# Kernel optimization log

Measured on AMD Instinct MI355X. Metric: run time of the kernel, lower is better.

The kernel has to match this reference:

```python
import math
import jax, jax.numpy as jnp
from jax import lax


D_MODEL = 1024
BATCH = 4
SEQ = 8192
DEPTH = 4

N_MIXERS = 2
N_A = (DEPTH + 1) // 2
N_B = DEPTH // 2
A_HEADS = 16
A_QK_DIM = 64
A_V_DIM = 64
A_KV_RANK = 256
IDX_HEADS = 8
IDX_DIM = 64
TOPK_MAX = 256
A_SPLITS = [A_HEADS * A_QK_DIM,
            A_HEADS * A_QK_DIM + A_KV_RANK,
            A_HEADS * A_QK_DIM + A_KV_RANK + IDX_HEADS * IDX_DIM,
            A_HEADS * A_QK_DIM + A_KV_RANK + IDX_HEADS * IDX_DIM + IDX_DIM]
A_IN = A_SPLITS[-1] + IDX_HEADS
B_HEADS = 8
B_HEAD_DIM = 64
B_QK = 2 * B_HEADS * B_HEAD_DIM
B_IN = 3 * B_QK
REL_BUCKETS = 32
REL_MAX_DIST = 128
BIAS_HEADS = A_HEADS
D_FF = 4 * D_MODEL
Q_BLOCK = 128
LN_EPS = 1e-5
NEG = -1e30
DN_ALPHA = (2 * DEPTH) ** 0.25
DN_BETA = (8 * DEPTH) ** -0.25


def _layer_norm(x, g, b):
    xf = x.astype(jnp.float32)
    mu = jnp.mean(xf, -1, keepdims=True)
    var = jnp.mean(jnp.square(xf - mu), -1, keepdims=True)
    return ((xf - mu) * lax.rsqrt(var + LN_EPS)).astype(x.dtype) * g + b


def _rms_norm(x, g):
    xf = x.astype(jnp.float32)
    return (xf * lax.rsqrt(jnp.mean(xf * xf, -1, keepdims=True) + LN_EPS)).astype(x.dtype) * g


def _rel_bucket(dist):
    n = jnp.maximum(dist, 0)
    max_exact = REL_BUCKETS // 2
    nf = jnp.maximum(n, 1).astype(jnp.float32)
    large = max_exact + (jnp.log(nf / max_exact) / math.log(REL_MAX_DIST / max_exact)
                         * (REL_BUCKETS - max_exact)).astype(jnp.int32)
    large = jnp.minimum(large, REL_BUCKETS - 1)
    return jnp.where(n < max_exact, n, large)


def _to_blocks(a):
    B, S = a.shape[:2]
    return jnp.moveaxis(a.reshape(B, S // Q_BLOCK, Q_BLOCK, *a.shape[2:]), 1, 0)


def _from_blocks(a):
    nb, B, Q = a.shape[:3]
    return jnp.moveaxis(a, 0, 1).reshape(B, nb * Q, *a.shape[3:])


def _dsa_mixer(h, w_in, kv_norm, w_uk, w_uv, w_o, rel_bias):
    B, S, _ = h.shape
    topk = min(TOPK_MAX, S // 4)
    proj = h @ w_in
    q, ckv, iq, ik, iw = jnp.split(proj, A_SPLITS, axis=-1)
    q = q.reshape(B, S, A_HEADS, A_QK_DIM)
    ckv = _rms_norm(ckv, kv_norm)
    iq = iq.reshape(B, S, IDX_HEADS, IDX_DIM)
    iw = iw * (IDX_HEADS ** -0.5 * IDX_DIM ** -0.5)
    pos = jnp.arange(S, dtype=jnp.int32)

    def block(args):
        qb, iqb, iwb, tpos = args
        idx_logits = jnp.einsum('bqhd,bsd->bhqs', iqb, ik).astype(jnp.float32)
        score = jnp.einsum('bhqs,bqh->bqs', jax.nn.relu(idx_logits), iwb.astype(jnp.float32))
        causal = pos[None, :] <= tpos[:, None]
        score = jnp.where(causal[None], score, -jnp.inf)
        _, sel = lax.top_k(score, topk)
        valid = sel <= tpos[None, :, None]
        kv_sel = jax.vmap(lambda cb, ib: cb[ib])(ckv, sel)
        q_lat = jnp.einsum('bqhd,hdr->bqhr', qb, w_uk) * (A_QK_DIM ** -0.5)
        logits = jnp.einsum('bqhr,bqkr->bhqk', q_lat, kv_sel).astype(jnp.float32)
        bias = rel_bias[_rel_bucket(tpos[None, :, None] - sel)]
        logits = logits + jnp.transpose(bias, (0, 3, 1, 2))
        logits = jnp.where(valid[:, None], logits, NEG)
        p = jax.nn.softmax(logits, axis=-1).astype(h.dtype)
        o_lat = jnp.einsum('bhqk,bqkr->bqhr', p, kv_sel)
        return jnp.einsum('bqhr,hrd->bqhd', o_lat, w_uv)

    o = lax.map(block, (_to_blocks(q), _to_blocks(iq), _to_blocks(iw),
                        pos.reshape(S // Q_BLOCK, Q_BLOCK)))
    o = _from_blocks(o)
    return o.reshape(B, S, A_HEADS * A_V_DIM) @ w_o


def _diff_mixer(h, w_in, lam, subln_g, w_o, rel_bias, layer_idx):
    B, S, _ = h.shape
    lam_init = 0.8 - 0.6 * math.exp(-0.3 * layer_idx)
    proj = h @ w_in
    q, k, v = jnp.split(proj, 3, axis=-1)
    q = q.reshape(B, S, B_HEADS, 2, B_HEAD_DIM) * (B_HEAD_DIM ** -0.5)
    k = k.reshape(B, S, B_HEADS, 2, B_HEAD_DIM)
    v = v.reshape(B, S, B_HEADS, 2 * B_HEAD_DIM)
    lam_f = lam.astype(jnp.float32)
    lam_full = (jnp.exp(jnp.sum(lam_f[0] * lam_f[1])) - jnp.exp(jnp.sum(lam_f[2] * lam_f[3]))
                + lam_init)
    pos = jnp.arange(S, dtype=jnp.int32)

    def block(args):
        qb, tpos = args
        logits = jnp.einsum('bqhmd,bshmd->bhmqs', qb, k).astype(jnp.float32)
        bias = rel_bias[_rel_bucket(tpos[:, None] - pos[None, :])]
        bias = jnp.transpose(bias.reshape(Q_BLOCK, S, B_HEADS, 2), (2, 3, 0, 1))
        causal = pos[None, :] <= tpos[:, None]
        logits = jnp.where(causal, logits + bias, NEG)
        p = jax.nn.softmax(logits, axis=-1)
        a = p[:, :, 0] - lam_full * p[:, :, 1]
        return jnp.einsum('bhqs,bshe->bqhe', a.astype(h.dtype), v)

    o = _from_blocks(lax.map(block, (_to_blocks(q), pos.reshape(S // Q_BLOCK, Q_BLOCK))))
    o = _rms_norm(o, subln_g) * (1.0 - lam_init)
    return o.reshape(B, S, B_HEADS * 2 * B_HEAD_DIM) @ w_o


def _sqrelu_mlp(h, w1, w2):
    return jnp.square(jax.nn.relu(h @ w1)) @ w2


def setup_inputs(seed: int = 0) -> dict:
    key = jax.random.key(seed)
    ks = jax.random.split(key, 20)
    nrm = lambda k, shape, s: jax.random.normal(k, shape, jnp.float32) * s
    D = D_MODEL
    b_w_in = nrm(ks[10], (N_B, D, B_IN), D ** -0.5)
    b_w_in = b_w_in.at[..., 2 * B_QK:].multiply(DN_BETA)
    return {
        'x': nrm(ks[0], (BATCH, SEQ, D), 1.0),
        'c': nrm(ks[1], (BATCH, D), 1.0),
        'rel_bias': nrm(ks[2], (REL_BUCKETS, BIAS_HEADS), 0.5),
        'ada_w': nrm(ks[3], (DEPTH, D, 6 * D), 0.1 * D ** -0.5),
        'ada_b': nrm(ks[4], (DEPTH, 6 * D), 0.01),
        'ln_g': 1.0 + nrm(ks[5], (DEPTH, 2, D), 0.02),
        'ln_b': nrm(ks[6], (DEPTH, 2, D), 0.02),
        'a_w_in': nrm(ks[7], (N_A, D, A_IN), D ** -0.5),
        'a_kv_norm': 1.0 + nrm(ks[8], (N_A, A_KV_RANK), 0.02),
        'a_w_uk': nrm(ks[9], (N_A, A_HEADS, A_QK_DIM, A_KV_RANK), A_KV_RANK ** -0.5),
        'a_w_uv': nrm(ks[11], (N_A, A_HEADS, A_KV_RANK, A_V_DIM), DN_BETA * A_KV_RANK ** -0.5),
        'a_w_o': nrm(ks[12], (N_A, A_HEADS * A_V_DIM, D), DN_BETA * (A_HEADS * A_V_DIM) ** -0.5),
        'b_w_in': b_w_in,
        'b_lambda': nrm(ks[13], (N_B, 4, B_HEAD_DIM), 0.1),
        'b_subln': 1.0 + nrm(ks[14], (N_B, 2 * B_HEAD_DIM), 0.02),
        'b_w_o': nrm(ks[15], (N_B, B_QK, D), DN_BETA * B_QK ** -0.5),
        'mlp_w1': nrm(ks[16], (DEPTH, D, D_FF), D ** -0.5),
        'mlp_w2': nrm(ks[17], (DEPTH, D_FF, D), DN_BETA * D_FF ** -0.5),
    }


def reference(x, c, rel_bias, ada_w, ada_b, ln_g, ln_b,
              a_w_in, a_kv_norm, a_w_uk, a_w_uv, a_w_o,
              b_w_in, b_lambda, b_subln, b_w_o,
              mlp_w1, mlp_w2):
    mod = jnp.einsum('bd,lde->lbe', jax.nn.silu(c), ada_w) + ada_b[:, None]
    for i in range(DEPTH):
        sh_t, sc_t, g_t, sh_c, sc_c, g_c = [m[:, None] for m in jnp.split(mod[i], 6, axis=-1)]
        h = x * (1.0 + sc_t) + sh_t
        j = i // N_MIXERS
        if i % N_MIXERS == 0:
            y = _dsa_mixer(h, a_w_in[j], a_kv_norm[j], a_w_uk[j], a_w_uv[j], a_w_o[j], rel_bias)
        else:
            y = _diff_mixer(h, b_w_in[j], b_lambda[j], b_subln[j], b_w_o[j], rel_bias, i)
        x = _layer_norm(DN_ALPHA * x + (1.0 + g_t) * y, ln_g[i, 0], ln_b[i, 0])
        h = x * (1.0 + sc_c) + sh_c
        y = _sqrelu_mlp(h, mlp_w1[i], mlp_w2[i])
        x = _layer_norm(DN_ALPHA * x + (1.0 + g_c) * y, ln_g[i, 1], ln_b[i, 1])
    return x
```

## Files before the change

### kernel.hip

```cpp
#include <hip/hip_runtime.h>
#include <hip/hip_cooperative_groups.h>
#include <stdint.h>
#include <stdio.h>
namespace cg = cooperative_groups;

typedef unsigned short u16;
typedef short bf16x8 __attribute__((ext_vector_type(8)));
typedef short s16x4 __attribute__((ext_vector_type(4)));
typedef float f32x16 __attribute__((ext_vector_type(16)));
typedef float f32x4 __attribute__((ext_vector_type(4)));
typedef float f32x2 __attribute__((ext_vector_type(2)));
typedef __bf16 bf16x2_t __attribute__((ext_vector_type(2)));
typedef unsigned u32x4 __attribute__((ext_vector_type(4)));
typedef unsigned u32x2 __attribute__((ext_vector_type(2)));
typedef __attribute__((address_space(3))) s16x4* lds_s16x4_ptr;

#define DI __device__ __forceinline__
#ifndef PROBE_DUP
#define PROBE_DUP 0
#endif

constexpr int D = 1024, NBATCH = 4, S = 8192, T = NBATCH * S;
constexpr int A_INP = 2048;
constexpr float DN_ALPHA = 1.6817928305074292f;
// ... 69 lines not shown

DI void tconv_phase(const float* __restrict__ src, u16* __restrict__ dst, int batch, int R, int C, int Cpad, char* smem,
                    int bid, int nb) {
  float* tile = (float*)smem;
  const int tid = opq_tid();
  const int tr = R / 64, tc = Cpad / 64;
  const int ntiles = batch * tr * tc;
  for (int it0 = 0; it0 < ntiles; it0 += nb) {
    const int it = (it0 + bid < ntiles) ? it0 + bid : ntiles - 1;
    const int bi = it / (tr * tc);
    const int rem = it - bi * (tr * tc);
    const int ri = rem / tc, ci = rem - ri * tc;
    const float* s = src + (size_t)bi * R * C;
    u16* d = dst + (size_t)bi * Cpad * R;
    __syncthreads();
#pragma unroll
    for (int k = 0; k < 4; k++) {
      const int r = (tid >> 4) + 16 * k;
      const int cl = (tid & 15) * 4;
      const int cc = ci * 64 + cl;
      f32x4 v = {0.f, 0.f, 0.f, 0.f};
      if (cc < C) v = *(const f32x4*)(s + (size_t)(ri * 64 + r) * C + cc);
      tile[r * 65 + cl + 0] = v[0];
      tile[r * 65 + cl + 1] = v[1];
      tile[r * 65 + cl + 2] = v[2];
      tile[r * 65 + cl + 3] = v[3];
    }
    __syncthreads();
#pragma unroll
    for (int k = 0; k < 2; k++) {
      const int cl = (tid >> 3) + 32 * k;
      const int r8 = (tid & 7) * 8;
      u32x4 o;
      o[0] = pk2(tile[(r8 + 0) * 65 + cl], tile[(r8 + 1) * 65 + cl]);
      o[1] = pk2(tile[(r8 + 2) * 65 + cl], tile[(r8 + 3) * 65 + cl]);
      o[2] = pk2(tile[(r8 + 4) * 65 + cl], tile[(r8 + 5) * 65 + cl]);
      o[3] = pk2(tile[(r8 + 6) * 65 + cl], tile[(r8 + 7) * 65 + cl]);
      *(u32x4*)(d + (size_t)(ci * 64 + cl) * R + ri * 64 + r8) = o;
    }
  }
}

DI void mod_phase(const Params& p, float* mod, char* smem, int bid, int nb) {
  float* sc = (float*)smem;
  float* red = sc + 4096;
  const int tid = opq_tid(), lane = tid & 63, w = __builtin_amdgcn_readfirstlane(tid >> 6);
  __syncthreads();
  for (int i = tid; i < 4096; i += 256) {
    float v = p.c[i];
    sc[i] = v / (1.f + expf(-v));
  }
  __syncthreads();
  for (int it = bid; it < 4 * 384; it += nb) {
    const int l = it / 384, e0 = (it - l * 384) * 16;
    const int ds = lane >> 4, ec = lane & 15;
    const float* wp = p.ada_w + ((size_t)l * 1024 + w * 256 + ds) * 6144 + e0 + ec;
    float a0 = 0, a1 = 0, a2 = 0, a3 = 0;
#pragma unroll 16
    for (int d = 0; d < 64; d++) {
      float wv = wp[(size_t)(4 * d) * 6144];
      int dd = w * 256 + 4 * d + ds;
      a0 += sc[dd] * wv;
      a1 += sc[1024 + dd] * wv;
      a2 += sc[2048 + dd] * wv;
      a3 += sc[3072 + dd] * wv;
    }
    a0 += __shfl_xor(a0, 16); a0 += __shfl_xor(a0, 32);
    a1 += __shfl_xor(a1, 16); a1 += __shfl_xor(a1, 32);
    a2 += __shfl_xor(a2, 16); a2 += __shfl_xor(a2, 32);
    a3 += __shfl_xor(a3, 16); a3 += __shfl_xor(a3, 32);
    if (lane < 16) {
      red[(w * 4 + 0) * 16 + lane] = a0;
      red[(w * 4 + 1) * 16 + lane] = a1;
      red[(w * 4 + 2) * 16 + lane] = a2;
      red[(w * 4 + 3) * 16 + lane] = a3;
    }
    __syncthreads();
    if (tid < 64) {
      const int b = tid >> 4, e = tid & 15;
      float sm = red[(0 * 4 + b) * 16 + e] + red[(1 * 4 + b) * 16 + e] + red[(2 * 4 + b) * 16 + e] + red[(3 * 4 + b) * 16 + e] +
                 p.ada_b[l * 6144 + e0 + e];
      mod[((size_t)l * 4 + b) * 6144 + e0 + e] = sm;
    }
    __syncthreads();
  }
}

DI void h0_phase(const float* __restrict__ x, const float* __restrict__ mod0, u16* __restrict__ h, int bid, int nb) {
  const size_t n8 = (size_t)T * 1024 / 8;
  for (size_t i = (size_t)bid * 256 + opq_tid(); i < n8; i += (size_t)nb * 256) {
    const size_t e = i * 8;
    const int t = (int)(e >> 10), d = (int)(e & 1023), b = t >> 13;
    const float* m = mod0 + (size_t)b * 6144;
    f32x4 v0 = *(const f32x4*)(x + e), v1 = *(const f32x4*)(x + e + 4);
    f32x4 sh0 = *(const f32x4*)(m + d), sh1 = *(const f32x4*)(m + d + 4);
    f32x4 sc0 = *(const f32x4*)(m + 1024 + d), sc1 = *(const f32x4*)(m + 1024 + d + 4);
    v0 = v0 * (1.f + sc0) + sh0;
    v1 = v1 * (1.f + sc1) + sh1;
    u32x4 o;
    o[0] = pk2(v0[0], v0[1]);
    o[1] = pk2(v0[2], v0[3]);
    o[2] = pk2(v1[0], v1[1]);
    o[3] = pk2(v1[2], v1[3]);
    *(u32x4*)(h + e) = o;
  }
}

DI void ln_phase(float* z, const float* __restrict__ g, const float* __restrict__ bt, const float* modn, int sh_off,
                 u16* __restrict__ h, int bid, int nb) {
  const int tid = opq_tid(), lane = tid & 63, w = __builtin_amdgcn_readfirstlane(tid >> 6);
  for (int row = bid * 4 + w; row < T; row += nb * 4) {
    f32x4* zp = (f32x4*)(z + (size_t)row * 1024);
    f32x4 v[4];
#pragma unroll
    for (int c = 0; c < 4; c++) v[c] = zp[c * 64 + lane];
    float s = 0;
#pragma unroll
    for (int c = 0; c < 4; c++) s += v[c][0] + v[c][1] + v[c][2] + v[c][3];
    const float mu = wave_sum(s) * (1.f / 1024.f);
    float q = 0;
#pragma unroll
    for (int c = 0; c < 4; c++) {
      v[c] = v[c] - mu;
      q += v[c][0] * v[c][0] + v[c][1] * v[c][1] + v[c][2] * v[c][2] + v[c][3] * v[c][3];
    }
    const float rstd = rsqrtf(wave_sum(q) * (1.f / 1024.f) + LN_EPS);
    const int b = row >> 13;
#pragma unroll
    for (int c = 0; c < 4; c++) {
      const int d = c * 256 + lane * 4;
      f32x4 y = v[c] * rstd * *(const f32x4*)(g + d) + *(const f32x4*)(bt + d);
      zp[c * 64 + lane] = y;
      if (modn) {
        const float* m = modn + (size_t)b * 6144 + sh_off;
        f32x4 hv = y * (1.f + *(const f32x4*)(m + 1024 + d)) + *(const f32x4*)(m + d);
        u32x2 o;
        o[0] = pk2(hv[0], hv[1]);
        o[1] = pk2(hv[2], hv[3]);
        *(u32x2*)(h + (size_t)row * 1024 + d) = o;
      }
    }
  }
}

enum { EPI_AIN = 0, EPI_BIN = 1, EPI_RES = 2, EPI_SQRELU = 3 };
struct EpiArgs {
  u16 *o0, *o1, *o2;
  float *f0, *f1;
  const float* xin;
  const float* g;
};

template <int EPI>
DI void gemm_phase(const u16* __restrict__ A, const u16* __restrict__ Bt, int M, int N, int K, const EpiArgs& ea,
                   char* smem, int bid, int nb) {
  constexpr int MI = 4, BM = 64 * MI, BN = 256;
  u16* As = (u16*)smem;
  u16* Bs = As + BM * 72;
  const int tid = opq_tid8(), lane = tid & 63, w = __builtin_amdgcn_readfirstlane(tid >> 6), wm = w >> 2, wn = w & 3, l31 = lane & 31, lh = lane >> 5;
  const int ntn = N / BN, ntm = M / BM, nt = ntn * ntm, nk = K / 64;
  const int lr = tid >> 3, lc = (tid & 7) * 8;
  const int xcd = bid & 7, nbx = nb >> 3, cntx = (ntm >> 3) * ntn;
  (void)nt;
  for (int sq = bid >> 3; sq < cntx; sq += nbx) {
    const int tmx = sq / ntn, tn = sq - tmx * ntn;
    const int tm = tmx * 8 + xcd;
    const int m0 = tm * BM, n0 = tn * BN;
    f32x16 acc[MI][2];
#pragma unroll
    for (int i = 0; i < MI; i++)
#pragma unroll
      for (int j = 0; j < 2; j++)
#pragma unroll
        for (int r = 0; r < 16; r++) acc[i][j][r] = 0.f;
    u32x4 ra[4], rb[4];
    const u16* ap = A + (size_t)(m0 + lr) * K + lc;
    const u16* bp = Bt + (size_t)(n0 + lr) * K + lc;
#pragma unroll
    for (int i = 0; i < 4; i++) ra[i] = *(const u32x4*)(ap + (size_t)i * 64 * K);
#pragma unroll
    for (int i = 0; i < 4; i++) rb[i] = *(const u32x4*)(bp + (size_t)i * 64 * K);
    __syncthreads();
#pragma unroll
    for (int i = 0; i < 4; i++) *(u32x4*)&As[(lr + 64 * i) * 72 + lc] = ra[i];
#pragma unroll
    for (int i = 0; i < 4; i++) *(u32x4*)&Bs[(lr + 64 * i) * 72 + lc] = rb[i];
    __syncthreads();
    for (int kt = 0; kt < nk; kt++) {
      if (kt + 1 < nk) {
#pragma unroll
        for (int i = 0; i < 4; i++) ra[i] = *(const u32x4*)(ap + (size_t)i * 64 * K + (kt + 1) * 64);
#pragma unroll
        for (int i = 0; i < 4; i++) rb[i] = *(const u32x4*)(bp + (size_t)i * 64 * K + (kt + 1) * 64);
      }
#pragma unroll
      for (int ks = 0; ks < 4; ks++) {
        bf16x8 af[MI], b0, b1;
#pragma unroll
        for (int i = 0; i < MI; i++) af[i] = *(const bf16x8*)&As[(wm * 32 * MI + 32 * i + l31) * 72 + ks * 16 + lh * 8];
        b0 = *(const bf16x8*)&Bs[(wn * 64 + l31) * 72 + ks * 16 + lh * 8];
        b1 = *(const bf16x8*)&Bs[(wn * 64 + 32 + l31) * 72 + ks * 16 + lh * 8];
#pragma unroll
        for (int i = 0; i < MI; i++) {
          acc[i][0] = mfma32(b0, af[i], acc[i][0]);
          acc[i][1] = mfma32(b1, af[i], acc[i][1]);
        }
      }
      __syncthreads();
      if (kt + 1 < nk) {
#pragma unroll
        for (int i = 0; i < 4; i++) *(u32x4*)&As[(lr + 64 * i) * 72 + lc] = ra[i];
#pragma unroll
        for (int i = 0; i < 4; i++) *(u32x4*)&Bs[(lr + 64 * i) * 72 + lc] = rb[i];
        __syncthreads();
      }
    }
    const int bidx = m0 >> 13;
#pragma unroll
    for (int i = 0; i < MI; i++) {
      const int row = m0 + wm * 32 * MI + 32 * i + l31;
#pragma unroll
      for (int j = 0; j < 2; j++) {
#pragma unroll
        for (int r4 = 0; r4 < 4; r4++) {
          const int col = n0 + wn * 64 + 32 * j + 8 * r4 + 4 * lh;
          float v[4];
#pragma unroll
          for (int q = 0; q < 4; q++) v[q] = acc[i][j][4 * r4 + q];
          if (EPI == EPI_AIN) {
            if (col < 1024) {
              u32x2 o;
              o[0] = pk2(v[0], v[1]);
              o[1] = pk2(v[2], v[3]);
              *(u32x2*)(ea.o0 + (size_t)row * 1024 + col) = o;
            } else if (col < 1280) {
              *(f32x4*)(ea.f0 + (size_t)row * 256 + (col - 1024)) = (f32x4){v[0], v[1], v[2], v[3]};
            } else if (col < 1792) {
              u32x2 o;
              o[0] = pk2(v[0], v[1]);
              o[1] = pk2(v[2], v[3]);
              *(u32x2*)(ea.o1 + (size_t)row * 512 + (col - 1280)) = o;
            } else if (col < 1856) {
              const int d = col - 1792;
              const int sidx = row & 8191;
              const size_t off = (size_t)(row >> 13) * S * 64 +
                                 ((size_t)((sidx >> 5) * 4 + (d >> 4)) * 64 + 32 * ((d >> 3) & 1) + (sidx & 31)) * 8 + (d & 7);
              u32x2 o;
              o[0] = pk2(v[0], v[1]);
              o[1] = pk2(v[2], v[3]);
              *(u32x2*)(ea.o2 + off) = o;
            } else if (col < 1864) {
              const float sc = 0.044194173824159216f;
              *(f32x4*)(ea.f1 + (size_t)row * 8 + (col - 1856)) = (f32x4){v[0] * sc, v[1] * sc, v[2] * sc, v[3] * sc};
            }
          } else if (EPI == EPI_BIN) {
            if (col < 1024) {
              const float sc = 0.125f * LOG2E;
              u32x2 o;
              o[0] = pk2(v[0] * sc, v[1] * sc);
              o[1] = pk2(v[2] * sc, v[3] * sc);
              *(u32x2*)(ea.o0 + (size_t)row * 1024 + col) = o;
            } else if (col < 2048) {
              u32x2 o;
              o[0] = pk2(v[0], v[1]);
              o[1] = pk2(v[2], v[3]);
              *(u32x2*)(ea.o1 + (size_t)row * 1024 + (col - 1024)) = o;
            } else {
              const int cv = col - 2048;
#pragma unroll
              for (int q = 0; q < 4; q++) ea.o2[((size_t)bidx * 1024 + cv + q) * 8192 + (row & 8191)] = f2bf(v[q]);
            }
          } else if (EPI == EPI_RES) {
            const f32x4 gg = *(const f32x4*)(ea.g + (size_t)bidx * 6144 + col);
            const size_t o = (size_t)row * 1024 + col;
            const f32x4 xv = *(const f32x4*)(ea.xin + o);
            f32x4 r;
#pragma unroll
            for (int q = 0; q < 4; q++) r[q] = DN_ALPHA * xv[q] + (1.f + gg[q]) * v[q];
            *(f32x4*)(ea.f0 + o) = r;
          } else {
            float r[4];
#pragma unroll
            for (int q = 0; q < 4; q++) {
              r[q] = v[q] > 0.f ? v[q] : 0.f;
              r[q] = r[q] * r[q];
            }
            u32x2 o;
            o[0] = pk2(r[0], r[1]);
            o[1] = pk2(r[2], r[3]);
            *(u32x2*)(ea.o0 + (size_t)row * 4096 + col) = o;
          }
        }
      }
    }
  }
}

DI void ckvnorm_phase(const float* __restrict__ raw, const float* __restrict__ g, u16* __restrict__ outp, int bid,
                      int nb) {
  const int tid = opq_tid(), lane = tid & 63, w = __builtin_amdgcn_readfirstlane(tid >> 6);
  const f32x4 gg = *(const f32x4*)(g + lane * 4);
  for (int row = bid * 4 + w; row < T; row += nb * 4) {
    f32x4 v = *(const f32x4*)(raw + (size_t)row * 256 + lane * 4);
    float ss = v[0] * v[0] + v[1] * v[1] + v[2] * v[2] + v[3] * v[3];
    ss = wave_sum(ss);
    const float r = rsqrtf(ss * (1.f / 256.f) + LN_EPS);
    u32x2 o;
    o[0] = pk2(v[0] * r * gg[0], v[1] * r * gg[1]);
    o[1] = pk2(v[2] * r * gg[2], v[3] * r * gg[3]);
    *(u32x2*)(outp + (size_t)row * 256 + lane * 4) = o;
  }
}

DI unsigned mono_key(float s) {
  unsigned u = __float_as_uint(s);
  return (u & 0x80000000u) ? ~u : (u | 0x80000000u);
}
DI float mono_inv(unsigned k) {
  unsigned u = (k & 0x80000000u) ? (k & 0x7fffffffu) : ~k;
  return __uint_as_float(u);
}
DI float relu_i(float x) {
  int i = __float_as_int(x);
  return __int_as_float(i > 0 ? i : 0);
}
DI int wcount(bool f) { return __popcll(__ballot(f)); }

template <bool EXACT>
DI void compact4(float* vals, u16* idxs, int* cnt, int lane, float* thr_out) {
  constexpr int NPL = CAP / 64;
  unsigned key[4][NPL];
  int n[4];
#pragma unroll
  for (int q = 0; q < 4; q++) n[q] = cnt[q];
#pragma unroll
  for (int q = 0; q < 4; q++)
#pragma unroll
    for (int j = 0; j < NPL; j++) {
      const int e = j * 64 + lane;
      key[q][j] = (e < n[q]) ? mono_key(vals[q * CAP + e]) : 0u;
    }
  unsigned Tk[4] = {0u, 0u, 0u, 0u};
  constexpr int LOWBIT = EXACT ? 0 : 18;
#pragma unroll 1
  for (int bit = 31; bit >= LOWBIT; bit--) {
#pragma unroll
    for (int q = 0; q < 4; q++) {
      const unsigned cand = Tk[q] | (1u << bit);
      int c = 0;
#pragma unroll
      for (int j = 0; j < NPL; j++) c += wcount(key[q][j] >= cand);
      Tk[q] = (c >= TOPK) ? cand : Tk[q];
      if (q == 1) __builtin_amdgcn_sched_barrier(0);
    }
  }
  unsigned I[4] = {0xffffu, 0xffffu, 0xffffu, 0xffffu};
  if (EXACT) {
    unsigned ix[4][NPL];
    int need[4];
#pragma unroll
    for (int q = 0; q < 4; q++) {
      int cgt = 0;
#pragma unroll
      for (int j = 0; j < NPL; j++) {
        const int e = j * 64 + lane;
        ix[q][j] = (e < n[q]) ? (unsigned)idxs[q * CAP + e] : 0xffffu;
        cgt += wcount(key[q][j] > Tk[q]);
      }
      need[q] = TOPK - cgt;
      I[q] = 0u;
    }
#pragma unroll 1
    for (int bit = 13; bit >= 0; bit--) {
#pragma unroll
      for (int q = 0; q < 4; q++) {
        const unsigned cand = I[q] | (1u << bit);
        int c = 0;
#pragma unroll
        for (int j = 0; j < NPL; j++) c += wcount(key[q][j] == Tk[q] && ix[q][j] < cand);
        I[q] = (c < need[q]) ? cand : I[q];
        if (q == 1) __builtin_amdgcn_sched_barrier(0);
      }
    }
  }
  const unsigned long long lt = (1ull << lane) - 1ull;
#pragma unroll
  for (int q = 0; q < 4; q++) {
    if (n[q] > TOPK) {
      int base = 0;
#pragma unroll
      for (int j = 0; j < NPL; j++) {
        const int e = j * 64 + lane;
        const bool in = e < n[q];
        const float v = in ? vals[q * CAP + e] : 0.f;
        const unsigned ixv = in ? (unsigned)idxs[q * CAP + e] : 0xffffu;
        const bool keep = (key[q][j] > Tk[q]) || (key[q][j] == Tk[q] && ixv <= I[q]);
        const unsigned long long m = __ballot(keep);
        if (keep) {
          const int pos = base + __popcll(m & lt);
          vals[q * CAP + pos] = v;
          idxs[q * CAP + pos] = (u16)ixv;
        }
        base += __popcll(m);
      }
      if (lane == 0) cnt[q] = base;
      thr_out[q] = mono_inv(Tk[q]);
    }
  }
}

DI void indexer_phase(const u16* __restrict__ iq, const u16* __restrict__ ik, const float* __restrict__ iw,
                      u16* __restrict__ sel, char* smem, int bid, int nb) {
  constexpr int WBYTES = 4 * CAP * 4 + 4 * CAP * 2 + 64;
  const int tid = opq_tid(), lane = tid & 63, w = __builtin_amdgcn_readfirstlane(tid >> 6), l31 = lane & 31, u = lane >> 5;
  float* vals = (float*)(smem + w * WBYTES);
  u16* idxs = (u16*)(smem + w * WBYTES + 4 * CAP * 4);
  int* cnt = (int*)(smem + w * WBYTES + 4 * CAP * 4 + 4 * CAP * 2);
  const int nitems = NBATCH * (S / 16);
  const int nrounds = (nitems + nb - 1) / nb;
  __syncthreads();
  for (int rd = 0; rd < nrounds; rd++) {
    const int it = rd * nb + ((rd & 1) ? (nb - 1 - bid) : bid);
    if (it >= nitems) continue;
    const int b = it & 3, qg = (S / 16 - 1) - (it >> 2);
    const int t0 = qg * 16;
    const int tw = t0 + 4 * w;
    const size_t tb = (size_t)b * S;
    bf16x8 aq[4];
    {
      const int g = l31 >> 3, up = (l31 >> 2) & 1, j = l31 & 3;
      const int ql = 2 * up + (g >> 1), hd = 4 * (g & 1) + j;
      const u16* qp = iq + (tb + tw + ql) * 512 + hd * 64 + u * 8;
#pragma unroll
      for (int ks = 0; ks < 4; ks++) aq[ks] = *(const bf16x8*)(qp + ks * 16);
    }
    float wq[2][8];
#pragma unroll
    for (int qq = 0; qq < 2; qq++) {
      const float* wp = iw + (tb + tw + 2 * u + qq) * 8;
      f32x4 w0 = *(const f32x4*)wp, w1 = *(const f32x4*)(wp + 4);
#pragma unroll
      for (int h = 0; h < 4; h++) {
        wq[qq][h] = w0[h];
        wq[qq][4 + h] = w1[h];
      }
    }
    float thr[2] = {-INFINITY, -INFINITY};
    __builtin_amdgcn_wave_barrier();
// ... 456 lines not shown
          *(u32x2*)(o + (tb + t) * 1024 + h * 128 + e) = ov;
        }
    }
  }
}

#define XB_TMO      128
#define XB_XCNT(j)  (256  + 64 * (j))
#define XB_XSUB(j)  (1280 + 64 * (j))
#define XB_XGEN(j)  (2304 + 64 * (j))
#define XB_TOP      3328
#define XB_TOPGEN   3392
#define XCD_BAR_WORDS 3456
#define XB_SPIN_CAP (1u << 20)
#define LAS __attribute__((address_space(3)))
DI unsigned xb_ld(unsigned* p) { return __hip_atomic_load(p, __ATOMIC_RELAXED, __HIP_MEMORY_SCOPE_AGENT); }
DI unsigned xb_add(unsigned* p, unsigned v) { return __hip_atomic_fetch_add(p, v, __ATOMIC_RELAXED, __HIP_MEMORY_SCOPE_AGENT); }
DI unsigned xb_xcc_id() { return (unsigned)__builtin_amdgcn_s_getreg((3 << 11) | 20) & 0xFu; }
#define XB_SPIN(cond, bar) do { unsigned _sp = 0; while (cond) { __builtin_amdgcn_s_sleep(1); \
    if ((++_sp & 255u) == 0u) { if (xb_ld(&(bar)[XB_TMO])) break; if (_sp > XB_SPIN_CAP) { atomicAdd(&(bar)[XB_TMO], 1u); break; } } } } while (0)
struct XcdBarrier {
  unsigned* bar;
  unsigned x;
  volatile LAS unsigned* st;
};
DI XcdBarrier xcd_barrier_post(unsigned* bar, volatile LAS unsigned* st) {
  XcdBarrier b;
  b.bar = bar;
  b.x = xb_xcc_id();
  b.st = st;
  if (threadIdx.x == 0) (void)xb_add(&bar[XB_XCNT(b.x)], 1u);
  return b;
}
DI void xcd_barrier_complete(unsigned* bar, unsigned x, unsigned& nloc, unsigned& nx) {
  const unsigned G = gridDim.x * gridDim.y * gridDim.z;
  unsigned sum, cnt, mine, sp = 0u;
  for (;;) {
    sum = 0u; cnt = 0u; mine = 0u;
#pragma unroll
    for (unsigned j = 0; j < 16; ++j) {
      const unsigned c = xb_ld(&bar[XB_XCNT(j)]);
      sum += c;
      cnt += (c > 0u) ? 1u : 0u;
      mine = (j == x) ? c : mine;
    }
    if (sum == G) break;
    __builtin_amdgcn_s_sleep(1);
    if ((++sp & 255u) == 0u) { if (xb_ld(&bar[XB_TMO])) break; if (sp > XB_SPIN_CAP) { atomicAdd(&bar[XB_TMO], 1u); break; } }
  }
  nloc = mine > 0u ? mine : 1u;
  nx = cnt > 0u ? cnt : 1u;
}
DI void xcd_barrier(const XcdBarrier& b0) {
  asm volatile("s_waitcnt vmcnt(0)" ::: "memory");
  __syncthreads();
  if (threadIdx.x == 0) {
    XcdBarrier b = b0;
    b.x = __builtin_amdgcn_readfirstlane(xb_xcc_id());
    unsigned* bar = b.bar;
    asm volatile("" : "+s"(bar));
    __builtin_amdgcn_s_waitcnt(0);
    unsigned nloc = b.st[0], nx = b.st[1];
    if (nloc == 0u) { xcd_barrier_complete(bar, b.x, nloc, nx); b.st[0] = nloc; b.st[1] = nx; }
    const unsigned old = xb_add(&bar[XB_XSUB(b.x)], 1u);
    const unsigned gen = old / nloc;
    if (old + 1u == (gen + 1u) * nloc) {
      __builtin_amdgcn_fence(__ATOMIC_RELEASE, "agent");
      asm volatile("s_waitcnt vmcnt(0)" ::: "memory");
      const unsigned og = xb_add(&bar[XB_TOP], 1u);
      const unsigned tg = og / nx;
      if (og + 1u == (tg + 1u) * nx) xb_add(&bar[XB_TOPGEN], 1u);
      else XB_SPIN(xb_ld(&bar[XB_TOPGEN]) == tg, bar);
      __builtin_amdgcn_fence(__ATOMIC_ACQUIRE, "agent");
      xb_add(&bar[XB_XGEN(b.x)], 1u);
      asm volatile("s_waitcnt vmcnt(0)" ::: "memory");
    } else {
      XB_SPIN(xb_ld(&bar[XB_XGEN(b.x)]) == gen, bar);
      __builtin_amdgcn_fence(__ATOMIC_ACQUIRE, "agent");
      asm volatile("s_waitcnt vmcnt(0)" ::: "memory");
    }
  }
  __syncthreads();
}

#define DECL_WS_PTRS(ws) \
  u16* w_ain = (u16*)(ws + W_AIN); \
  u16* w_uk = (u16*)(ws + W_UK); \
  u16* w_uv = (u16*)(ws + W_UV); \
  u16* w_ao = (u16*)(ws + W_AO); \
  u16* w_bin = (u16*)(ws + W_BIN); \
  u16* w_bo = (u16*)(ws + W_BO); \
  u16* w_w1 = (u16*)(ws + W_W1); \
  u16* w_w2 = (u16*)(ws + W_W2); \
  float* mod = (float*)(ws + WS_MOD); \
  u16* hbuf = (u16*)(ws + WS_H); \
  char* big = ws + WS_BIG; \
  u16* qbuf = (u16*)(big + B_Q); \
  u16* iqbuf = (u16*)(big + B_IQ); \
  u16* ikbuf = (u16*)(big + B_IK); \
  float* iwbuf = (float*)(big + B_IW); \
  float* ckvraw = (float*)(big + B_CKVRAW); \
  u16* ckvn = (u16*)(big + B_CKVN); \
  u16* selbuf = (u16*)(big + B_SEL); \
  u16* kbuf = (u16*)(big + B_K); \
  u16* vtbuf = (u16*)(big + B_VT); \
  u16* obuf = (u16*)(big + B_O); \
  u16* hid = (u16*)big;

__global__ void __launch_bounds__(512, 2) hybrid_fwd(Params p) {
  __shared__ __attribute__((aligned(16))) char smem[2 * LDS_BYTES];
  cg::grid_group grid = cg::this_grid();
  const int bid = blockIdx.x, nb = gridDim.x;
  const int half = __builtin_amdgcn_readfirstlane((int)(threadIdx.x >> 8));
  const int vb = half * nb + bid, nvb = 2 * nb;
  char* smh = smem + half * LDS_BYTES;
  char* ws = p.ws;
  unsigned* bar = (unsigned*)(ws + WS_BAR);
  volatile LAS unsigned* xst = (volatile LAS unsigned*)(smem + 2 * LDS_BYTES - 16);
  if (threadIdx.x < 2) xst[threadIdx.x] = 0u;
  __syncthreads();
  const XcdBarrier xb = xcd_barrier_post(bar, xst);

  {
  DECL_WS_PTRS(ws)
  (void)qbuf; (void)iqbuf; (void)ikbuf; (void)iwbuf; (void)ckvraw; (void)ckvn; (void)selbuf; (void)kbuf; (void)vtbuf; (void)obuf; (void)hid;
  tconv_phase(p.a_w_in, w_ain, 2, 1024, 1864, A_INP, smh, vb, nvb);
  tconv_phase(p.a_w_uk, w_uk, 32, 64, 256, 256, smh, vb, nvb);
  tconv_phase(p.a_w_uv, w_uv, 32, 256, 64, 64, smh, vb, nvb);
  tconv_phase(p.a_w_o, w_ao, 2, 1024, 1024, 1024, smh, vb, nvb);
  tconv_phase(p.b_w_in, w_bin, 2, 1024, 3072, 3072, smh, vb, nvb);
  tconv_phase(p.b_w_o, w_bo, 2, 1024, 1024, 1024, smh, vb, nvb);
  tconv_phase(p.mlp_w1, w_w1, 4, 1024, 4096, 4096, smh, vb, nvb);
  tconv_phase(p.mlp_w2, w_w2, 4, 4096, 1024, 1024, smh, vb, nvb);
  mod_phase(p, mod, smh, vb, nvb);
  grid.sync();
  h0_phase(p.x, mod, hbuf, vb, nvb);
  xcd_barrier(xb);
  }

#pragma unroll 1
  for (int sl = 0; sl < 8; sl++) {
    char* wsl = p.ws;
    asm volatile("" : "+s"(wsl));
    DECL_WS_PTRS(wsl)
    const int i = sl >> 1, j = i >> 1;
    const float* modi = mod + (size_t)i * 4 * 6144;
    const u16* Ares;
    const u16* Wres;
    int Kres, goff;
    if ((sl & 1) == 0) {
      if ((i & 1) == 0) {
        EpiArgs ea{};
        ea.o0 = qbuf; ea.f0 = ckvraw; ea.o1 = iqbuf; ea.o2 = ikbuf; ea.f1 = iwbuf;
        for (int rep = 0; rep < (PROBE_DUP == 4 ? 2 : 1); rep++) gemm_phase<EPI_AIN>(hbuf, w_ain + (size_t)j * A_INP * 1024, T, A_INP, 1024, ea, smem, bid, nb);
        xcd_barrier(xb);
        ckvnorm_phase(ckvraw, p.a_kv_norm + j * 256, ckvn, vb, nvb);
        for (int rep = 0; rep < (PROBE_DUP == 2 ? 2 : 1); rep++) indexer_phase(iqbuf, ikbuf, iwbuf, selbuf, smh, vb, nvb);
        xcd_barrier(xb);
        for (int rep = 0; rep < (PROBE_DUP == 3 ? 2 : 1); rep++) sparse_phase(qbuf, ckvn, selbuf, w_uk + (size_t)j * 16 * 256 * 64, w_uv + (size_t)j * 16 * 256 * 64, p.rel_bias,
                     hbuf, obuf, smh, vb, nvb);
        xcd_barrier(xb);
        Wres = w_ao + (size_t)j * 1024 * 1024;
      } else {
        EpiArgs ea{};
        ea.o0 = qbuf; ea.o1 = kbuf; ea.o2 = vtbuf;
        for (int rep = 0; rep < (PROBE_DUP == 4 ? 2 : 1); rep++) gemm_phase<EPI_BIN>(hbuf, w_bin + (size_t)j * 3072 * 1024, T, 3072, 1024, ea, smem, bid, nb);
        xcd_barrier(xb);
        for (int rep = 0; rep < (PROBE_DUP == 1 ? 2 : 1); rep++) diffattn_phase(qbuf, kbuf, vtbuf, obuf, p.rel_bias, p.b_lambda + j * 256, p.b_subln + j * 128, i, smem, bid, nb);
        xcd_barrier(xb);
        Wres = w_bo + (size_t)j * 1024 * 1024;
      }
      Ares = obuf; Kres = 1024; goff = 2 * 1024;
    } else {
      EpiArgs ea{};
      ea.o0 = hid;
      for (int rep = 0; rep < (PROBE_DUP == 4 ? 2 : 1); rep++) gemm_phase<EPI_SQRELU>(hbuf, w_w1 + (size_t)i * 4096 * 1024, T, 4096, 1024, ea, smem, bid, nb);
      xcd_barrier(xb);
      Ares = hid; Wres = w_w2 + (size_t)i * 4096 * 1024; Kres = 4096; goff = 5 * 1024;
    }
    {
      EpiArgs ea{};
      ea.f0 = p.out;
      ea.xin = (sl == 0) ? p.x : (const float*)p.out;
      ea.g = modi + goff;
      gemm_phase<EPI_RES>(Ares, Wres, T, 1024, Kres, ea, smem, bid, nb);
    }
    xcd_barrier(xb);
    {
      const float* modn = ((sl & 1) == 0) ? modi : (i < 3 ? modi + 4 * 6144 : (const float*)nullptr);
      const int sh_off = ((sl & 1) == 0) ? 3 * 1024 : 0;
      ln_phase(p.out, p.ln_g + (size_t)(i * 2 + (sl & 1)) * 1024, p.ln_b + (size_t)(i * 2 + (sl & 1)) * 1024, modn, sh_off,
               hbuf, vb, nvb);
    }
    xcd_barrier(xb);
  }
}

extern "C" void kernel_launch(void* const* d_in, const int* in_sizes, int n_in, void* d_out, int out_size, void* d_ws,
                              size_t ws_size, hipStream_t stream) {
  static int grid_blocks = 0;
  if (!grid_blocks) {
    int dev = 0, cus = 0, per_cu = 0;
    hipGetDevice(&dev);
    hipDeviceGetAttribute(&cus, hipDeviceAttributeMultiprocessorCount, dev);
    hipOccupancyMaxActiveBlocksPerMultiprocessor(&per_cu, hybrid_fwd, 512, 0);
    (void)per_cu;
    grid_blocks = cus;
    if (grid_blocks > 256) grid_blocks = 256;
  }
  Params p{};
  p.x = (const float*)d_in[0];
  p.c = (const float*)d_in[1];
  p.rel_bias = (const float*)d_in[2];
  p.ada_w = (const float*)d_in[3];
  p.ada_b = (const float*)d_in[4];
  p.ln_g = (const float*)d_in[5];
  p.ln_b = (const float*)d_in[6];
  p.a_w_in = (const float*)d_in[7];
  p.a_kv_norm = (const float*)d_in[8];
  p.a_w_uk = (const float*)d_in[9];
  p.a_w_uv = (const float*)d_in[10];
  p.a_w_o = (const float*)d_in[11];
  p.b_w_in = (const float*)d_in[12];
  p.b_lambda = (const float*)d_in[13];
  p.b_subln = (const float*)d_in[14];
  p.b_w_o = (const float*)d_in[15];
  p.mlp_w1 = (const float*)d_in[16];
  p.mlp_w2 = (const float*)d_in[17];
  p.out = (float*)d_out;
  p.ws = (char*)d_ws;
  hipMemsetAsync((char*)d_ws + WS_BAR, 0, XCD_BAR_WORDS * 4, stream);
  void* args[] = {&p};
  hipError_t e = hipLaunchCooperativeKernel((void*)hybrid_fwd, dim3(grid_blocks), dim3(512), args, 0, stream);
  if (e != hipSuccess) fprintf(stderr, "cooperative launch failed: %s (grid %d)\n", hipGetErrorString(e), grid_blocks);
}
```

Baseline: 10.84 ms.

## Replace GEMM phases with 8-wave ping-pong pipelined GEMM using direct global-to-LDS loads

Adds a new GEMM phase that stages A and B tiles straight into swizzled LDS with global_load_lds, double-buffers two half-tiles per operand, and interleaves LDS reads, MFMA 16x16 bursts with raised priority, and barriers in a hand-scheduled ping-pong across wave groups. All four projection GEMMs (attention in-projections, MLP up and down/residual) now use it, and the epilogue is factored into a shared helper. The aim is to hide global and LDS latency behind matrix work and avoid the register round trip in tile loading. It relies on precise waitcnt and barrier counts and on K being a multiple of 128, so a wrong count would silently race.

```diff
diff --git a/kernel.hip b/kernel.hip
--- a/kernel.hip
+++ b/kernel.hip
@@ -245,6 +245,73 @@
 };
 
 template <int EPI>
+DI void epi_store4(const EpiArgs& ea, int row, int col, const float* v, int bidx) {
+  if (EPI == EPI_AIN) {
+    if (col < 1024) {
+      u32x2 o;
+      o[0] = pk2(v[0], v[1]);
+      o[1] = pk2(v[2], v[3]);
+      *(u32x2*)(ea.o0 + (size_t)row * 1024 + col) = o;
+    } else if (col < 1280) {
+      *(f32x4*)(ea.f0 + (size_t)row * 256 + (col - 1024)) = (f32x4){v[0], v[1], v[2], v[3]};
+    } else if (col < 1792) {
+      u32x2 o;
+      o[0] = pk2(v[0], v[1]);
+      o[1] = pk2(v[2], v[3]);
+      *(u32x2*)(ea.o1 + (size_t)row * 512 + (col - 1280)) = o;
+    } else if (col < 1856) {
+      const int d = col - 1792;
+      const int sidx = row & 8191;
+      const size_t off = (size_t)(row >> 13) * S * 64 +
+                         ((size_t)((sidx >> 5) * 4 + (d >> 4)) * 64 + 32 * ((d >> 3) & 1) + (sidx & 31)) * 8 + (d & 7);
+      u32x2 o;
+      o[0] = pk2(v[0], v[1]);
+      o[1] = pk2(v[2], v[3]);
+      *(u32x2*)(ea.o2 + off) = o;
+    } else if (col < 1864) {
+      const float sc = 0.044194173824159216f;
+      *(f32x4*)(ea.f1 + (size_t)row * 8 + (col - 1856)) = (f32x4){v[0] * sc, v[1] * sc, v[2] * sc, v[3] * sc};
+    }
+  } else if (EPI == EPI_BIN) {
+    if (col < 1024) {
+      const float sc = 0.125f * LOG2E;
+      u32x2 o;
+      o[0] = pk2(v[0] * sc, v[1] * sc);
+      o[1] = pk2(v[2] * sc, v[3] * sc);
+      *(u32x2*)(ea.o0 + (size_t)row * 1024 + col) = o;
+    } else if (col < 2048) {
+      u32x2 o;
+      o[0] = pk2(v[0], v[1]);
+      o[1] = pk2(v[2], v[3]);
+      *(u32x2*)(ea.o1 + (size_t)row * 1024 + (col - 1024)) = o;
+    } else {
+      const int cv = col - 2048;
+#pragma unroll
+      for (int q = 0; q < 4; q++) ea.o2[((size_t)bidx * 1024 + cv + q) * 8192 + (row & 8191)] = f2bf(v[q]);
+    }
+  } else if (EPI == EPI_RES) {
+    const f32x4 gg = *(const f32x4*)(ea.g + (size_t)bidx * 6144 + col);
+    const size_t o = (size_t)row * 1024 + col;
+    const f32x4 xv = *(const f32x4*)(ea.xin + o);
+    f32x4 r;
+#pragma unroll
+    for (int q = 0; q < 4; q++) r[q] = DN_ALPHA * xv[q] + (1.f + gg[q]) * v[q];
+    *(f32x4*)(ea.f0 + o) = r;
+  } else {
+    float r[4];
+#pragma unroll
+    for (int q = 0; q < 4; q++) {
+      r[q] = v[q] > 0.f ? v[q] : 0.f;
+      r[q] = r[q] * r[q];
+    }
+    u32x2 o;
+    o[0] = pk2(r[0], r[1]);
+    o[1] = pk2(r[2], r[3]);
+    *(u32x2*)(ea.o0 + (size_t)row * 4096 + col) = o;
+  }
+}
+
+template <int EPI>
 DI void gemm_phase(const u16* __restrict__ A, const u16* __restrict__ Bt, int M, int N, int K, const EpiArgs& ea,
                    char* smem, int bid, int nb) {
   constexpr int MI = 4, BM = 64 * MI, BN = 256;
@@ -320,73 +387,151 @@
           float v[4];
 #pragma unroll
           for (int q = 0; q < 4; q++) v[q] = acc[i][j][4 * r4 + q];
-          if (EPI == EPI_AIN) {
-            if (col < 1024) {
-              u32x2 o;
-              o[0] = pk2(v[0], v[1]);
-              o[1] = pk2(v[2], v[3]);
-              *(u32x2*)(ea.o0 + (size_t)row * 1024 + col) = o;
-            } else if (col < 1280) {
-              *(f32x4*)(ea.f0 + (size_t)row * 256 + (col - 1024)) = (f32x4){v[0], v[1], v[2], v[3]};
-            } else if (col < 1792) {
-              u32x2 o;
-              o[0] = pk2(v[0], v[1]);
-              o[1] = pk2(v[2], v[3]);
-              *(u32x2*)(ea.o1 + (size_t)row * 512 + (col - 1280)) = o;
-            } else if (col < 1856) {
-              const int d = col - 1792;
-              const int sidx = row & 8191;
-              const size_t off = (size_t)(row >> 13) * S * 64 +
-                                 ((size_t)((sidx >> 5) * 4 + (d >> 4)) * 64 + 32 * ((d >> 3) & 1) + (sidx & 31)) * 8 + (d & 7);
-              u32x2 o;
-              o[0] = pk2(v[0], v[1]);
-              o[1] = pk2(v[2], v[3]);
-              *(u32x2*)(ea.o2 + off) = o;
-            } else if (col < 1864) {
-              const float sc = 0.044194173824159216f;
-              *(f32x4*)(ea.f1 + (size_t)row * 8 + (col - 1856)) = (f32x4){v[0] * sc, v[1] * sc, v[2] * sc, v[3] * sc};
-            }
-          } else if (EPI == EPI_BIN) {
-            if (col < 1024) {
-              const float sc = 0.125f * LOG2E;
-              u32x2 o;
-              o[0] = pk2(v[0] * sc, v[1] * sc);
-              o[1] = pk2(v[2] * sc, v[3] * sc);
-              *(u32x2*)(ea.o0 + (size_t)row * 1024 + col) = o;
-            } else if (col < 2048) {
-              u32x2 o;
-              o[0] = pk2(v[0], v[1]);
-              o[1] = pk2(v[2], v[3]);
-              *(u32x2*)(ea.o1 + (size_t)row * 1024 + (col - 1024)) = o;
-            } else {
-              const int cv = col - 2048;
-#pragma unroll
-              for (int q = 0; q < 4; q++) ea.o2[((size_t)bidx * 1024 + cv + q) * 8192 + (row & 8191)] = f2bf(v[q]);
-            }
-          } else if (EPI == EPI_RES) {
-            const f32x4 gg = *(const f32x4*)(ea.g + (size_t)bidx * 6144 + col);
-            const size_t o = (size_t)row * 1024 + col;
-            const f32x4 xv = *(const f32x4*)(ea.xin + o);
-            f32x4 r;
-#pragma unroll
-            for (int q = 0; q < 4; q++) r[q] = DN_ALPHA * xv[q] + (1.f + gg[q]) * v[q];
-            *(f32x4*)(ea.f0 + o) = r;
-          } else {
-            float r[4];
-#pragma unroll
-            for (int q = 0; q < 4; q++) {
-              r[q] = v[q] > 0.f ? v[q] : 0.f;
-              r[q] = r[q] * r[q];
-            }
-            u32x2 o;
-            o[0] = pk2(r[0], r[1]);
-            o[1] = pk2(r[2], r[3]);
-            *(u32x2*)(ea.o0 + (size_t)row * 4096 + col) = o;
+          epi_store4<EPI>(ea, row, col, v, bidx);
+        }
+      }
+    }
+  }
+}
+
+DI int g8_lds_byte(int r, int c) {
+  int st = (r >> 4) * 2 + (c >> 5), rr = r & 15, cc = c & 31, ob = rr * 64 + cc * 2;
+  return st * 1024 + (ob ^ (((ob >> 9) & 1) << 5));
+}
+DI void g8_stage_rc(int b, int& R, int& C) {
+  int st = b / 1024, sb = b % 1024, swz = sb ^ (((sb >> 9) & 1) << 5);
+  R = (st >> 1) * 16 + swz / 64;
+  C = (st & 1) * 32 + (swz % 64) / 2;
+}
+typedef __attribute__((address_space(3))) unsigned* lds_u32_ptr;
+
+template <int EPI>
+DI void gemm8p_phase(const u16* __restrict__ A, const u16* __restrict__ Bt, int M, int N, int K, const EpiArgs& ea,
+                     char* smem, int bid, int nb) {
+  constexpr int BK = 64, HALF = 128, HT = HALF * BK;
+  u16* shm = (u16*)smem;
+  const int tid = opq_tid8(), lane = tid & 63, wid = __builtin_amdgcn_readfirstlane(tid >> 6);
+  const int wr = wid >> 2, wc = wid & 3, fr = lane & 15, fq = lane >> 4;
+#define G8_SA(b, h) (shm + ((b) * 2 + (h)) * HT)
+#define G8_SB(b, h) (shm + (4 + (b) * 2 + (h)) * HT)
+  int g8o0, g8o1;
+  {
+    int r_, c_;
+    g8_stage_rc(tid * 16, r_, c_);
+    g8o0 = r_ * K + c_;
+    g8_stage_rc(tid * 16 + 8192, r_, c_);
+    g8o1 = r_ * K + c_;
+  }
+#define G8_STAGE(P, BASE, br, kt)                                                                                   \
+  do {                                                                                                               \
+    const u16* _gp = BASE + (size_t)(br) * K + (size_t)(kt) * BK;                                                    \
+    asm volatile("" : "+s"(_gp));                \
+    __builtin_amdgcn_global_load_lds((const unsigned*)(_gp + (unsigned)g8o0), (lds_u32_ptr)((char*)(P) + tid * 16), 16, 0, 0);        \
+    __builtin_amdgcn_global_load_lds((const unsigned*)(_gp + (unsigned)g8o1), (lds_u32_ptr)((char*)(P) + tid * 16 + 8192), 16, 0, 0); \
+  } while (0)
+  const int g8lane = (fr * 64 + fq * 16) ^ ((fr & 8) << 2);
+  const char* g8a = smem + g8lane + wr * 8192;
+  const char* g8b = smem + 4 * HT * 2 + g8lane + wc * 4096;
+#define G8_LDA(dst, b, h)                                                                                            \
+  _Pragma("unroll") for (int m = 0; m < 4; ++m) _Pragma("unroll") for (int k = 0; k < 2; ++k)                        \
+      dst[m][k] = *reinterpret_cast<const bf16x8*>(g8a + ((b) * 2 + (h)) * (HT * 2) + m * 2048 + k * 1024)
+#define G8_LDB(dst, b, h)                                                                                            \
+  _Pragma("unroll") for (int n = 0; n < 2; ++n) _Pragma("unroll") for (int k = 0; k < 2; ++k)                        \
+      dst[n][k] = *reinterpret_cast<const bf16x8*>(g8b + ((b) * 2 + (h)) * (HT * 2) + n * 2048 + k * 1024)
+#define G8_MMA(ai, bj, At_, Bt_)                                                                                     \
+  do {                                                                                                               \
+    __builtin_amdgcn_s_setprio(1);                                                                                   \
+    _Pragma("unroll") for (int m = 0; m < 4; ++m) _Pragma("unroll") for (int n = 0; n < 2; ++n)                      \
+        _Pragma("unroll") for (int k = 0; k < 2; ++k)                                                                \
+            acc[ai][bj][m][n] = mfma16(Bt_[n][k], At_[m][k], acc[ai][bj][m][n]);                                     \
+    __builtin_amdgcn_s_setprio(0);                                                                                   \
+  } while (0)
+#define G8_WAIT_V(n) asm volatile("s_waitcnt vmcnt(" #n ")" ::: "memory")
+#define G8_WAIT_L(n) asm volatile("s_waitcnt lgkmcnt(" #n ")" ::: "memory")
+#define G8_BAR __builtin_amdgcn_s_barrier()
+#define G8_SCHED __builtin_amdgcn_sched_barrier(0)
+  const int ntn = N / 256, ntm = M / 256, nt = K / BK;
+  const int xcd = bid & 7, nbx = nb >> 3, cntx = (ntm >> 3) * ntn;
+  for (int sq = bid >> 3; sq < cntx; sq += nbx) {
+    const int tmx = sq / ntn, tn = sq - tmx * ntn;
+    const int tm = tmx * 8 + xcd;
+    const int brow = tm * 256, bcol = tn * 256;
+    f32x4 acc[2][2][4][2];
+#pragma unroll
+    for (int a_ = 0; a_ < 2; a_++)
+#pragma unroll
+      for (int b_ = 0; b_ < 2; b_++)
+#pragma unroll
+        for (int m = 0; m < 4; m++)
+#pragma unroll
+          for (int n = 0; n < 2; n++) acc[a_][b_][m][n] = (f32x4){0.f, 0.f, 0.f, 0.f};
+    bf16x8 At[4][2], B0[2][2], B1[2][2];
+    asm volatile("s_waitcnt vmcnt(0) lgkmcnt(0)" ::: "memory");
+    __syncthreads();
+    G8_STAGE(G8_SB(0, 0), Bt, bcol, 0); G8_STAGE(G8_SA(0, 0), A, brow, 0);
+    G8_STAGE(G8_SB(0, 1), Bt, bcol + HALF, 0); G8_STAGE(G8_SA(0, 1), A, brow + HALF, 0);
+    if (wr == 1) G8_BAR;
+    G8_WAIT_V(4); G8_BAR;
+    G8_STAGE(G8_SB(1, 0), Bt, bcol, 1); G8_STAGE(G8_SA(1, 0), A, brow, 1); G8_STAGE(G8_SB(1, 1), Bt, bcol + HALF, 1);
+    G8_WAIT_V(6); G8_BAR;
+    for (int t = 0; t < nt - 2; t += 2) {
+      G8_LDB(B0, 0, 0); G8_SCHED; G8_LDA(At, 0, 0); G8_STAGE(G8_SA(1, 1), A, brow + HALF, t + 1);
+      G8_WAIT_L(8); G8_BAR; G8_WAIT_L(0); G8_MMA(0, 0, At, B0); G8_BAR; G8_SCHED;
+      G8_LDB(B1, 0, 1); G8_STAGE(G8_SB(0, 0), Bt, bcol, t + 2);
+      G8_BAR; G8_WAIT_L(0); G8_MMA(0, 1, At, B1); G8_BAR;
+      G8_LDA(At, 0, 1); G8_STAGE(G8_SA(0, 0), A, brow, t + 2);
+      G8_BAR; G8_WAIT_L(0); G8_MMA(1, 0, At, B0); G8_BAR; G8_SCHED;
+      G8_STAGE(G8_SB(0, 1), Bt, bcol + HALF, t + 2);
+      G8_WAIT_V(6); G8_BAR; G8_MMA(1, 1, At, B1); G8_BAR;
+      G8_LDB(B0, 1, 0); G8_SCHED; G8_LDA(At, 1, 0); G8_STAGE(G8_SA(0, 1), A, brow + HALF, t + 2);
+      G8_WAIT_L(8); G8_BAR; G8_WAIT_L(0); G8_MMA(0, 0, At, B0); G8_BAR; G8_SCHED;
+      G8_LDB(B1, 1, 1); G8_STAGE(G8_SB(1, 0), Bt, bcol, t + 3);
+      G8_BAR; G8_WAIT_L(0); G8_MMA(0, 1, At, B1); G8_BAR;
+      G8_LDA(At, 1, 1); G8_STAGE(G8_SA(1, 0), A, brow, t + 3);
+      G8_BAR; G8_WAIT_L(0); G8_MMA(1, 0, At, B0); G8_BAR; G8_SCHED;
+      G8_STAGE(G8_SB(1, 1), Bt, bcol + HALF, t + 3);
+      G8_WAIT_V(6); G8_BAR; G8_MMA(1, 1, At, B1); G8_BAR;
+    }
+    {
+      G8_LDB(B0, 0, 0); G8_LDA(At, 0, 0); G8_STAGE(G8_SA(1, 1), A, brow + HALF, nt - 1);
+      G8_BAR; G8_WAIT_L(0); G8_MMA(0, 0, At, B0); G8_BAR;
+      G8_LDB(B1, 0, 1); G8_BAR; G8_WAIT_L(0); G8_MMA(0, 1, At, B1); G8_BAR;
+      G8_LDA(At, 0, 1); G8_WAIT_V(4); G8_BAR; G8_WAIT_L(0); G8_MMA(1, 0, At, B0); G8_MMA(1, 1, At, B1); G8_BAR;
+    }
+    {
+      G8_LDB(B0, 1, 0); G8_LDA(At, 1, 0); G8_WAIT_V(2); G8_BAR; G8_WAIT_L(0); G8_MMA(0, 0, At, B0); G8_BAR;
+      G8_LDB(B1, 1, 1); G8_WAIT_V(0); G8_BAR; G8_WAIT_L(0); G8_MMA(0, 1, At, B1); G8_BAR;
+      G8_LDA(At, 1, 1); G8_BAR; G8_WAIT_L(0); G8_MMA(1, 0, At, B0); G8_MMA(1, 1, At, B1); G8_BAR;
+    }
+    if (wr == 0) G8_BAR;
+    const int bidx = brow >> 13;
+#pragma unroll
+    for (int ai = 0; ai < 2; ai++)
+#pragma unroll
+      for (int m = 0; m < 4; m++) {
+        const int row = brow + ai * HALF + wr * 64 + m * 16 + fr;
+#pragma unroll
+        for (int bj = 0; bj < 2; bj++)
+#pragma unroll
+          for (int n = 0; n < 2; n++) {
+            const int col = bcol + bj * HALF + wc * 32 + n * 16 + fq * 4;
+            float v[4];
+#pragma unroll
+            for (int q = 0; q < 4; q++) v[q] = acc[ai][bj][m][n][q];
+            epi_store4<EPI>(ea, row, col, v, bidx);
           }
-        }
-      }
-    }
-  }
+      }
+  }
+#undef G8_SA
+#undef G8_SB
+#undef G8_STAGE
+#undef G8_LDA
+#undef G8_LDB
+#undef G8_MMA
+#undef G8_WAIT_V
+#undef G8_WAIT_L
+#undef G8_BAR
+#undef G8_SCHED
 }
 
 DI void ckvnorm_phase(const float* __restrict__ raw, const float* __restrict__ g, u16* __restrict__ outp, int bid,
@@ -1149,7 +1294,7 @@
       if ((i & 1) == 0) {
         EpiArgs ea{};
         ea.o0 = qbuf; ea.f0 = ckvraw; ea.o1 = iqbuf; ea.o2 = ikbuf; ea.f1 = iwbuf;
-        for (int rep = 0; rep < (PROBE_DUP == 4 ? 2 : 1); rep++) gemm_phase<EPI_AIN>(hbuf, w_ain + (size_t)j * A_INP * 1024, T, A_INP, 1024, ea, smem, bid, nb);
+        for (int rep = 0; rep < (PROBE_DUP == 4 ? 2 : 1); rep++) gemm8p_phase<EPI_AIN>(hbuf, w_ain + (size_t)j * A_INP * 1024, T, A_INP, 1024, ea, smem, bid, nb);
         xcd_barrier(xb);
         ckvnorm_phase(ckvraw, p.a_kv_norm + j * 256, ckvn, vb, nvb);
         for (int rep = 0; rep < (PROBE_DUP == 2 ? 2 : 1); rep++) indexer_phase(iqbuf, ikbuf, iwbuf, selbuf, smh, vb, nvb);
@@ -1161,7 +1306,7 @@
       } else {
         EpiArgs ea{};
         ea.o0 = qbuf; ea.o1 = kbuf; ea.o2 = vtbuf;
-        for (int rep = 0; rep < (PROBE_DUP == 4 ? 2 : 1); rep++) gemm_phase<EPI_BIN>(hbuf, w_bin + (size_t)j * 3072 * 1024, T, 3072, 1024, ea, smem, bid, nb);
+        for (int rep = 0; rep < (PROBE_DUP == 4 ? 2 : 1); rep++) gemm8p_phase<EPI_BIN>(hbuf, w_bin + (size_t)j * 3072 * 1024, T, 3072, 1024, ea, smem, bid, nb);
         xcd_barrier(xb);
         for (int rep = 0; rep < (PROBE_DUP == 1 ? 2 : 1); rep++) diffattn_phase(qbuf, kbuf, vtbuf, obuf, p.rel_bias, p.b_lambda + j * 256, p.b_subln + j * 128, i, smem, bid, nb);
         xcd_barrier(xb);
@@ -1171,7 +1316,7 @@
     } else {
       EpiArgs ea{};
       ea.o0 = hid;
-      for (int rep = 0; rep < (PROBE_DUP == 4 ? 2 : 1); rep++) gemm_phase<EPI_SQRELU>(hbuf, w_w1 + (size_t)i * 4096 * 1024, T, 4096, 1024, ea, smem, bid, nb);
+      for (int rep = 0; rep < (PROBE_DUP == 4 ? 2 : 1); rep++) gemm8p_phase<EPI_SQRELU>(hbuf, w_w1 + (size_t)i * 4096 * 1024, T, 4096, 1024, ea, smem, bid, nb);
       xcd_barrier(xb);
       Ares = hid; Wres = w_w2 + (size_t)i * 4096 * 1024; Kres = 4096; goff = 5 * 1024;
     }
@@ -1180,7 +1325,7 @@
       ea.f0 = p.out;
       ea.xin = (sl == 0) ? p.x : (const float*)p.out;
       ea.g = modi + goff;
-      gemm_phase<EPI_RES>(Ares, Wres, T, 1024, Kres, ea, smem, bid, nb);
+      gemm8p_phase<EPI_RES>(Ares, Wres, T, 1024, Kres, ea, smem, bid, nb);
     }
     xcd_barrier(xb);
     {
```

Result: faster. 9.635 ms (-11.2%).
